# Optimization experiments

Measured on AMD Instinct MI355X. Metric: run time of the kernel, lower is better.

Reference implementation:

```python
"""Hybrid bidirectional encoder trunk (2 layers), conditioned by adaLN, applied to two request groups with shared weights.

Inputs:
  x_prompt (BATCH, SEQ, D_MODEL), x_sample (DEC_BATCH, DEC_SEQ, D_MODEL)
  c_prompt (BATCH, D_MODEL), c_sample (DEC_BATCH, D_MODEL)   per-sequence conditioning vectors
  weights (shared by both groups)
Outputs: (y_prompt (BATCH, SEQ, D_MODEL), y_sample (DEC_BATCH, DEC_SEQ, D_MODEL))

Layer l even: [short gated conv (A) || Conformer conv module (B)] -> SwiGLU FFN
Layer l odd : [chunked spatial-gating MLP (C) || Fourier mixing (D)] -> SwiGLU FFN
Each sub-layer: x = x + gate * f(RMSNorm(x) * (1 + scale) + shift), (shift, scale, gate) from c.
"""
import jax, jax.numpy as jnp
from jax import lax

D_MODEL = 1024
BATCH = 8
SEQ = 8192
DEPTH = 2
DEC_BATCH = 2
DEC_SEQ = 16384

N_EVEN = (DEPTH + 1) // 2
N_ODD = DEPTH // 2
D_A = 512
D_B = 512
K_A = 3
K_B = 31
D_C = 768
H_C = 6
DH_C = D_C // H_C
CHUNK = 128
D_D = 256
G_D = 4
DG_D = D_D // G_D
D_FF = ((8 * D_MODEL // 3 + 255) // 256) * 256
N_MOD = 6
EPS = 1e-6


def rmsnorm(x, g):
    x32 = x.astype(jnp.float32)
    y = x32 * lax.rsqrt(jnp.mean(x32 * x32, axis=-1, keepdims=True) + EPS)
    return y.astype(x.dtype) * g


def layernorm(x, g, b):
    x32 = x.astype(jnp.float32)
    mu = jnp.mean(x32, axis=-1, keepdims=True)
    var = jnp.mean(jnp.square(x32 - mu), axis=-1, keepdims=True)
    y = (x32 - mu) * lax.rsqrt(var + EPS)
    return y.astype(x.dtype) * g + b


def depthwise_conv(x, w):
    k, ch = w.shape
    return lax.conv_general_dilated(
        x, w[:, None, :].astype(x.dtype), window_strides=(1,), padding=[(k // 2, k // 2)],
        dimension_numbers=("NWC", "WIO", "NWC"), feature_group_count=ch)


def mixer_ab(h, w_in, conv_a, conv_b_w, conv_b_b, ln_g, ln_b, w_out):
    p = h @ w_in
    a_b, a_c, a_x, b_val, b_gate = jnp.split(
        p, [D_A, 2 * D_A, 3 * D_A, 3 * D_A + D_B], axis=-1)
    y_a = a_b * depthwise_conv(a_c * a_x, conv_a)
    g = b_val * jax.nn.sigmoid(b_gate)
    z = depthwise_conv(g, conv_b_w) + conv_b_b
    y_b = jax.nn.silu(layernorm(z, ln_g, ln_b))
    return jnp.concatenate([y_a, y_b], axis=-1) @ w_out


def mixer_cd(h, w_in, ln_g, ln_b, w_s, b_s, w_out):
    bsz, s, _ = h.shape
    p = h @ w_in
    u, v, f = jnp.split(p, [D_C, 2 * D_C], axis=-1)
    v = layernorm(v, ln_g, ln_b)
    vc = v.reshape(bsz, s // CHUNK, CHUNK, H_C, DH_C)
    sv = jnp.einsum('hpq,bnqhd->bnphd', w_s, vc) + b_s.T[None, None, :, :, None]
    y_c = u * sv.reshape(bsz, s, D_C)
    fg = f.reshape(bsz, s, G_D, DG_D).astype(jnp.float32)
    y_d = jnp.fft.fftn(fg, axes=(1, 3), norm="ortho").real.astype(h.dtype).reshape(bsz, s, D_D)
    return jnp.concatenate([y_c, y_d], axis=-1) @ w_out


def swiglu(h, w_in, w_out):
    gate, up = jnp.split(h @ w_in, 2, axis=-1)
    return (jax.nn.silu(gate) * up) @ w_out


def trunk(x, c, ada_w, ada_b, mix_norm_g, ffn_norm_g,
          ab_w_in, ab_conv_a, ab_conv_b_w, ab_conv_b_b, ab_ln_g, ab_ln_b, ab_w_out,
          cd_w_in, cd_ln_g, cd_ln_b, cd_w_s, cd_b_s, cd_w_out,
          ffn_w_in, ffn_w_out, final_g):
    sc = jax.nn.silu(c)
    for l in range(DEPTH):
        mod = (sc @ ada_w[l] + ada_b[l])[:, None, :]
        sh1, sc1, g1, sh2, sc2, g2 = jnp.split(mod, N_MOD, axis=-1)
        h = rmsnorm(x, mix_norm_g[l]) * (1 + sc1) + sh1
        if l % 2 == 0:
            i = l // 2
            m = mixer_ab(h, ab_w_in[i], ab_conv_a[i], ab_conv_b_w[i], ab_conv_b_b[i],
                         ab_ln_g[i], ab_ln_b[i], ab_w_out[i])
        else:
            i = l // 2
            m = mixer_cd(h, cd_w_in[i], cd_ln_g[i], cd_ln_b[i], cd_w_s[i], cd_b_s[i], cd_w_out[i])
        x = x + g1 * m
        h = rmsnorm(x, ffn_norm_g[l]) * (1 + sc2) + sh2
        x = x + g2 * swiglu(h, ffn_w_in[l], ffn_w_out[l])
    return rmsnorm(x, final_g)


def setup_inputs(seed: int = 0) -> dict:
    key = jax.random.key(seed)
    ks = jax.random.split(key, 32)
    f32 = jnp.float32
    D = D_MODEL

    def nrm(k, shape, scale):
        return jax.random.normal(k, shape, f32) * scale

    return {
        "x_prompt": nrm(ks[0], (BATCH, SEQ, D), 1.0),
        "x_sample": nrm(ks[1], (DEC_BATCH, DEC_SEQ, D), 1.0),
        "c_prompt": nrm(ks[2], (BATCH, D), 1.0),
        "c_sample": nrm(ks[3], (DEC_BATCH, D), 1.0),
        "ada_w": nrm(ks[4], (DEPTH, D, N_MOD * D), D ** -0.5),
        "ada_b": nrm(ks[5], (DEPTH, N_MOD * D), 0.02),
        "mix_norm_g": 1.0 + nrm(ks[6], (DEPTH, D), 0.02),
        "ffn_norm_g": 1.0 + nrm(ks[7], (DEPTH, D), 0.02),
        "ab_w_in": nrm(ks[8], (N_EVEN, D, 3 * D_A + 2 * D_B), D ** -0.5),
        "ab_conv_a": nrm(ks[9], (N_EVEN, K_A, D_A), K_A ** -0.5),
        "ab_conv_b_w": nrm(ks[10], (N_EVEN, K_B, D_B), K_B ** -0.5),
        "ab_conv_b_b": nrm(ks[11], (N_EVEN, D_B), 0.02),
        "ab_ln_g": 1.0 + nrm(ks[12], (N_EVEN, D_B), 0.02),
        "ab_ln_b": nrm(ks[13], (N_EVEN, D_B), 0.02),
        "ab_w_out": nrm(ks[14], (N_EVEN, D_A + D_B, D), (D_A + D_B) ** -0.5),
        "cd_w_in": nrm(ks[15], (N_ODD, D, 2 * D_C + D_D), D ** -0.5),
        "cd_ln_g": 1.0 + nrm(ks[16], (N_ODD, D_C), 0.02),
        "cd_ln_b": nrm(ks[17], (N_ODD, D_C), 0.02),
        "cd_w_s": nrm(ks[18], (N_ODD, H_C, CHUNK, CHUNK), CHUNK ** -0.5),
        "cd_b_s": nrm(ks[19], (N_ODD, H_C, CHUNK), 0.02),
        "cd_w_out": nrm(ks[20], (N_ODD, D_C + D_D, D), (D_C + D_D) ** -0.5),
        "ffn_w_in": nrm(ks[21], (DEPTH, D, 2 * D_FF), D ** -0.5),
        "ffn_w_out": nrm(ks[22], (DEPTH, D_FF, D), D_FF ** -0.5),
        "final_g": 1.0 + nrm(ks[23], (D,), 0.02),
    }


def reference(x_prompt, x_sample, c_prompt, c_sample, ada_w, ada_b, mix_norm_g, ffn_norm_g,
              ab_w_in, ab_conv_a, ab_conv_b_w, ab_conv_b_b, ab_ln_g, ab_ln_b, ab_w_out,
              cd_w_in, cd_ln_g, cd_ln_b, cd_w_s, cd_b_s, cd_w_out,
              ffn_w_in, ffn_w_out, final_g):
    y_prompt = trunk(x_prompt, c_prompt, ada_w, ada_b, mix_norm_g, ffn_norm_g,
                     ab_w_in, ab_conv_a, ab_conv_b_w, ab_conv_b_b, ab_ln_g, ab_ln_b, ab_w_out,
                     cd_w_in, cd_ln_g, cd_ln_b, cd_w_s, cd_b_s, cd_w_out,
                     ffn_w_in, ffn_w_out, final_g)
    y_sample = trunk(x_sample, c_sample, ada_w, ada_b, mix_norm_g, ffn_norm_g,
                     ab_w_in, ab_conv_a, ab_conv_b_w, ab_conv_b_b, ab_ln_g, ab_ln_b, ab_w_out,
                     cd_w_in, cd_ln_g, cd_ln_b, cd_w_s, cd_b_s, cd_w_out,
                     ffn_w_in, ffn_w_out, final_g)
    return (y_prompt, y_sample)
```

## Files before the change

### kernel.hip

```cpp
#include <hip/hip_runtime.h>
#include <hip/hip_cooperative_groups.h>
#include <cstdio>
namespace cg = cooperative_groups;

namespace pg8 {
#define PG8_LAS __attribute__((address_space(3)))
typedef unsigned short bf16_t;
typedef short bf16x8 __attribute__((ext_vector_type(8)));
typedef float f32x4 __attribute__((ext_vector_type(4)));
typedef unsigned u32x4 __attribute__((ext_vector_type(4)));
constexpr int BM = 256, BK = 64, HALF = 128, HTB = HALF * BK * 2  , STAGE_BYTES = 8 * HTB, NXCD = 8, WGM = 8;

__host__ __device__ __forceinline__ int lds_byte(int r, int c) { const int st = (r >> 4) * 2 + (c >> 5), rr = r & 15, cc = c & 31, ob = rr * 64 + cc * 2; return st * 1024 + (ob ^ (((ob >> 9) & 1) << 5)); }
__host__ __device__ __forceinline__ void stage_rc(int b, int& R, int& C) { const int st = b / 1024, sb = b % 1024, swz = sb ^ (((sb >> 9) & 1) << 5); R = (st >> 1) * 16 + swz / 64; C = (st & 1) * 32 + (swz % 64) / 2; }
__host__ __device__ __forceinline__ int perm32(int rho) { const int n = rho >> 4, i = rho & 15; return 8 * (i >> 2) + 4 * n + (i & 3); }

struct Unit { int pm, pn; };
struct Gemm { const bf16_t* A; const bf16_t* Bt; int M, N, K; size_t bseq; };
__device__ __forceinline__ int seq_of_pm(int pm) { return pm < 256 ? (pm >> 5) : 8 + ((pm - 256) >> 6); }

struct StaticOrder {
    int nM, nN, nwg, G, c;
    __host__ __device__ void init(int M, int N, int G_, int c_) { nM = M / BM; nN = N / BM; nwg = nM * nN; G = G_; c = c_; }
    __host__ __device__ bool next(int i, Unit& u) const {
// ... 61 lines not shown
            if (last && has_next) S.a_ready(nxt);
            PG8_LDB(B0, 0, 0); PG8_SCHED; PG8_LDA(At, 0, 0); PG8_STAGE(PG8_SA(1, 1), a1 + hstep, voffA);
            PG8_WAIT_L(8); PG8_BAR; PG8_WAIT_L(0); PG8_MMA(0, 0, At, B0); PG8_BAR; PG8_SCHED;
            PG8_LDB(B1, 0, 1); PG8_STAGE(PG8_SB(0, 0), b2, voffB);
            PG8_BAR; PG8_WAIT_L(0); PG8_MMA(0, 1, At, B1); PG8_BAR;
            PG8_LDA(At, 0, 1); PG8_STAGE(PG8_SA(0, 0), a2, voffA);
            PG8_BAR; PG8_WAIT_L(0); PG8_MMA(1, 0, At, B0); PG8_BAR; PG8_SCHED;
            PG8_STAGE(PG8_SB(0, 1), b2 + hstep, voffB);
            PG8_WAIT_V(6); PG8_BAR; PG8_MMA(1, 1, At, B1); PG8_BAR;
            PG8_LDB(B0, 1, 0); PG8_SCHED; PG8_LDA(At, 1, 0); PG8_STAGE(PG8_SA(0, 1), a2 + hstep, voffA);
            PG8_WAIT_L(8); PG8_BAR; PG8_WAIT_L(0); PG8_MMA(0, 0, At, B0); PG8_BAR; PG8_SCHED;
            PG8_LDB(B1, 1, 1); PG8_STAGE(PG8_SB(1, 0), b3, voffB);
            PG8_BAR; PG8_WAIT_L(0); PG8_MMA(0, 1, At, B1); PG8_BAR;
            PG8_LDA(At, 1, 1); PG8_STAGE(PG8_SA(1, 0), a3, voffA);
            PG8_BAR; PG8_WAIT_L(0); PG8_MMA(1, 0, At, B0); PG8_BAR; PG8_SCHED;
            PG8_STAGE(PG8_SB(1, 1), b3 + hstep, voffB);
            PG8_WAIT_V(6); PG8_BAR; PG8_MMA(1, 1, At, B1); PG8_BAR;
        }
        if constexpr (!Epi::AFTER_DRAIN) { E(acc, cur, wr, wc, fr, fq); S.done(cur); }
        if (!has_next) break;
#pragma unroll
        for (int a = 0; a < 2; ++a)
#pragma unroll
            for (int b = 0; b < 2; ++b)
#pragma unroll
                for (int m = 0; m < 4; ++m)
#pragma unroll
                    for (int n = 0; n < 2; ++n) acc[a][b][m][n] = (f32x4){0.f, 0.f, 0.f, 0.f};
        cur = nxt; cA = nA; cB = nB; ++ui;
    }
    PG8_WAIT_V(0);
    if (wr == 0) PG8_BAR;
    PG8_BAR;
    if constexpr (Epi::AFTER_DRAIN) { E.fused(acc, cur, wr, wc, fr, fq, lds, wid, lane); S.done(cur); }
#undef PG8_SA
#undef PG8_SB
#undef PG8_STAGE
#undef PG8_LDA
#undef PG8_LDB
#undef PG8_MMA
#undef PG8_WAIT_V
#undef PG8_WAIT_L
#undef PG8_BAR
#undef PG8_SCHED
}
}


using pg8::bf16_t; using pg8::bf16x8; using pg8::f32x4; using pg8::u32x4; using pg8::Unit;
typedef unsigned u32x2 __attribute__((ext_vector_type(2)));
#define LAS PG8_LAS
constexpr int T_TOK = 98304, T_P = 65536, DM = 1024, DFF = 2816;
constexpr int LDS_BYTES = 131072 + 16;
constexpr float EPSV = 1e-6f;

constexpr size_t WS_WAB_IN = 0;
constexpr size_t WS_WAB_OUT = WS_WAB_IN + (size_t)2560 * 1024 * 2;
constexpr size_t WS_WCD_IN = WS_WAB_OUT + (size_t)1024 * 1024 * 2;
constexpr size_t WS_WCD_OUT = WS_WCD_IN + (size_t)2048 * 1024 * 2;
constexpr size_t WS_WFFN_IN = WS_WCD_OUT + (size_t)1024 * 1024 * 2;
constexpr size_t WS_WFFN_OUT = WS_WFFN_IN + (size_t)2 * 5632 * 1024 * 2;
constexpr size_t WS_WS = WS_WFFN_OUT + (size_t)2 * 1024 * 2816 * 2;
constexpr size_t WS_MOD = WS_WS + (size_t)6 * 128 * 128 * 2;
constexpr size_t WS_DFT1 = WS_MOD + (size_t)2 * 10 * 6144 * 4;
constexpr size_t WS_DFT2A = WS_DFT1 + (size_t)256 * 256 * 2;
constexpr size_t WS_DFT2B = WS_DFT2A + (size_t)64 * 128 * 2;
constexpr size_t WS_H = WS_DFT2B + (size_t)128 * 256 * 2;
constexpr size_t WS_P = WS_H + (size_t)T_TOK * 1024 * 2;
constexpr size_t WS_Y1 = WS_P + (size_t)T_TOK * 2048 * 2;
constexpr size_t WS_RP = WS_P + (size_t)T_TOK * 2816 * 2;
constexpr size_t WS_BIAS = WS_RP + (size_t)4 * T_TOK * 16 * 4;
constexpr size_t WS_WF0 = WS_BIAS + (size_t)10 * (5632 + 2048 + 5632) * 4;
constexpr size_t WS_BAR = WS_WF0 + (size_t)10 * 5632 * 1024 * 2;
constexpr size_t WS_END = WS_BAR + 16384;
constexpr size_t DO_U = 0;
constexpr size_t DO_WCD = DO_U + (size_t)T_TOK * 1024 * 2;
constexpr size_t DO_WF1 = DO_WCD + (size_t)10 * 2048 * 1024 * 2;
constexpr size_t DO_END = DO_WF1 + (size_t)10 * 5632 * 1024 * 2;
static_assert(DO_END <= (size_t)T_TOK * 1024 * 4, "d_out scratch overflow");

#ifndef PROBE_SYNCS
#define PROBE_SYNCS 0
#endif
#ifndef PROBE_HOT
#define PROBE_HOT 0
#endif
#ifndef PROBE_MASK
#define PROBE_MASK 0
#endif
struct Params { const float* in[24]; float* out; unsigned char* ws; int ph_lo, ph_hi; };

__device__ __forceinline__ int tid_opaque() { int t = threadIdx.x; asm volatile("" : "+v"(t)); return t; }
__device__ __forceinline__ int seq_of(int row) { return row < T_P ? (row >> 13) : 8 + ((row - T_P) >> 14); }
__device__ __forceinline__ float bf2f(unsigned short b) { return __uint_as_float(((unsigned)b) << 16); }
__device__ __forceinline__ unsigned pk2(float lo, float hi) { return pg8::cvt_pk_bf16(lo, hi); }
__device__ __forceinline__ float sigm(float x) { return __builtin_amdgcn_rcpf(1.0f + __builtin_amdgcn_exp2f(-1.44269504f * x)); }
__device__ __forceinline__ float wave_sum(float v) {
#pragma unroll
    for (int o = 32; o >= 1; o >>= 1) v += __shfl_xor(v, o);
    return v;
}

template <int KIND> struct EpiAct {
    static constexpr bool PERM = true, AFTER_DRAIN = false;
    bf16_t* O; int ldc; const float* rowpart; const float* bias; int nbias;
    __device__ __forceinline__ void operator()(const f32x4 (&acc)[2][2][4][2], const Unit& u, int wr, int wc, int fr, int fq) const {
        asm volatile("" : "+v"(fr), "+v"(fq));
        const int row0 = u.pm * 256 + wr * 64 + fr;
        float rs[2][4]; f32x4 bv[2][2];
        if (rowpart) {
#pragma unroll
            for (int ai = 0; ai < 2; ++ai)
#pragma unroll
                for (int m = 0; m < 4; ++m) { const f32x4 pv = *(const f32x4*)(rowpart + (size_t)(row0 + ai * 128 + m * 16) * 16 + 4 * fq);
                    float ss = (pv[0] + pv[1]) + (pv[2] + pv[3]); ss += __shfl_xor(ss, 16); ss += __shfl_xor(ss, 32);
                    rs[ai][m] = __builtin_amdgcn_rsqf(ss * (1.0f / 1024.0f) + EPSV); }
            const float* bp = bias + (size_t)seq_of(u.pm * 256) * nbias + u.pn * 256 + wc * 32 + 8 * fq;
#pragma unroll
            for (int bj = 0; bj < 2; ++bj)
#pragma unroll
                for (int n = 0; n < 2; ++n) bv[bj][n] = *(const f32x4*)(bp + bj * 128 + 4 * n);
        } else {
#pragma unroll
            for (int ai = 0; ai < 2; ++ai)
#pragma unroll
                for (int m = 0; m < 4; ++m) rs[ai][m] = 1.0f;
#pragma unroll
            for (int bj = 0; bj < 2; ++bj)
#pragma unroll
                for (int n = 0; n < 2; ++n) bv[bj][n] = (f32x4){0.f, 0.f, 0.f, 0.f};
        }
        int mode, colbase;
        if (KIND == 2) { mode = 0; colbase = u.pn * 256; }
        else if (KIND == 1) { mode = 3; colbase = u.pn * 128; }
        else { if (u.pn < 2) { mode = 0; colbase = u.pn * 256; } else if (u.pn < 6) { mode = 1; colbase = 512 + (u.pn - 2) * 128; } else { mode = 2; colbase = 1024 + (u.pn - 6) * 128; } }
        const int col0 = colbase + wc * 32 + 8 * fq;
#pragma unroll
        for (int ai = 0; ai < 2; ++ai)
#pragma unroll
            for (int m = 0; m < 4; ++m) { bf16_t* rowp = O + (size_t)(row0 + ai * 128 + m * 16) * ldc + col0;
                const float sc = rs[ai][m];
                const f32x4 a0 = acc[ai][0][m][0] * sc + bv[0][0], a1 = acc[ai][0][m][1] * sc + bv[0][1], b0 = acc[ai][1][m][0] * sc + bv[1][0], b1 = acc[ai][1][m][1] * sc + bv[1][1];
                if (mode == 0) {
                    u32x4 w; w.x = pk2(a0[0], a0[1]); w.y = pk2(a0[2], a0[3]); w.z = pk2(a1[0], a1[1]); w.w = pk2(a1[2], a1[3]);
                    __builtin_nontemporal_store(w, (u32x4*)rowp);
                    w.x = pk2(b0[0], b0[1]); w.y = pk2(b0[2], b0[3]); w.z = pk2(b1[0], b1[1]); w.w = pk2(b1[2], b1[3]);
                    __builtin_nontemporal_store(w, (u32x4*)(rowp + 128));
                } else {
                    float r[8];
#pragma unroll
                    for (int j = 0; j < 4; ++j) {
                        if (mode == 1) { r[j] = a0[j] * b0[j]; r[4 + j] = a1[j] * b1[j]; }
                        else if (mode == 2) { r[j] = a0[j] * sigm(b0[j]); r[4 + j] = a1[j] * sigm(b1[j]); }
                        else { r[j] = a0[j] * sigm(a0[j]) * b0[j]; r[4 + j] = a1[j] * sigm(a1[j]) * b1[j]; } }
                    u32x4 w; w.x = pk2(r[0], r[1]); w.y = pk2(r[2], r[3]); w.z = pk2(r[4], r[5]); w.w = pk2(r[6], r[7]);
                    __builtin_nontemporal_store(w, (u32x4*)rowp); }
            }
    }
};
template <bool SRC_F32> struct EpiRes {
    static constexpr bool PERM = true, AFTER_DRAIN = false;
    const float* src0; const float* src1; bf16_t* X; const float* gate; float* rowpart;
    __device__ __forceinline__ void operator()(const f32x4 (&acc)[2][2][4][2], const Unit& u, int wr, int wc, int fr, int fq) const {
        asm volatile("" : "+v"(fr), "+v"(fq));
        const int rowl = wr * 64 + fr, col0 = u.pn * 256 + wc * 32 + 8 * fq, rbase = u.pm * 256;
        const int seq = seq_of(rbase);
// ... 288 lines not shown
            if (lane < 10) bo[(size_t)lane * N + n] = my;
        }
    }
    __syncthreads();
}

__device__ void phase_conv(const Params& p, unsigned char* smem) {
    const int tid = tid_opaque(), lane = tid & 63, wave = tid >> 6;
    const bf16_t* P0 = (const bf16_t*)(p.ws + WS_P);
    bf16_t* U = (bf16_t*)((unsigned char*)p.out + DO_U);
    bf16_t* gt = (bf16_t*)smem;
    float* zt = (float*)(smem + 94 * 1024);
    const float* wa = p.in[9];
    const float* wb = p.in[10];
    float w[31];
#pragma unroll
    for (int k = 0; k < 31; ++k) w[k] = wb[k * 512 + tid];
    const float bias = p.in[11][tid];
    float lg[8], lb[8];
#pragma unroll
    for (int i = 0; i < 8; ++i) { lg[i] = p.in[12][lane * 8 + i]; lb[i] = p.in[13][lane * 8 + i]; }
    for (int tile = blockIdx.x; tile < T_TOK / 64; tile += gridDim.x) {
        const int t0 = tile * 64, seq = seq_of(t0);
        const int s0 = seq < 8 ? seq * 8192 : T_P + (seq - 8) * 16384, s1 = s0 + (seq < 8 ? 8192 : 16384);
        for (int i = tid; i < 94 * 64; i += 512) { const int r = i >> 6, ch = i & 63, tok = t0 - 15 + r;
            u32x4 v = (u32x4){0u, 0u, 0u, 0u};
            if (tok >= s0 && tok < s1) v = *(const u32x4*)(P0 + (size_t)tok * 1536 + 1024 + ch * 8);
            *(u32x4*)(gt + r * 512 + ch * 8) = v; }
#pragma unroll 4
        for (int j = 0; j < 8; ++j) { const int i = tid + 512 * j, t = i >> 6, ch = i & 63, tok = t0 + t, c0 = ch * 8;
            const bf16_t* rp = P0 + (size_t)tok * 1536;
            const u32x4 ab = *(const u32x4*)(rp + c0), x0 = *(const u32x4*)(rp + 512 + c0);
            u32x4 xm = (u32x4){0u, 0u, 0u, 0u}, xp = (u32x4){0u, 0u, 0u, 0u};
            if (tok - 1 >= s0) xm = *(const u32x4*)(rp - 1536 + 512 + c0);
            if (tok + 1 < s1) xp = *(const u32x4*)(rp + 1536 + 512 + c0);
            const f32x4 w0a = *(const f32x4*)(wa + c0), w0b = *(const f32x4*)(wa + c0 + 4), w1a = *(const f32x4*)(wa + 512 + c0), w1b = *(const f32x4*)(wa + 512 + c0 + 4),
                        w2a = *(const f32x4*)(wa + 1024 + c0), w2b = *(const f32x4*)(wa + 1024 + c0 + 4);
            float r[8];
#pragma unroll
            for (int e = 0; e < 8; ++e) { const unsigned sh = (e & 1) * 16; const int q = e >> 1;
                const float fab = __uint_as_float((ab[q] >> sh) << 16), f0 = __uint_as_float((x0[q] >> sh) << 16), fm = __uint_as_float((xm[q] >> sh) << 16), fp = __uint_as_float((xp[q] >> sh) << 16);
                const float k0 = e < 4 ? w0a[e & 3] : w0b[e & 3], k1 = e < 4 ? w1a[e & 3] : w1b[e & 3], k2 = e < 4 ? w2a[e & 3] : w2b[e & 3];
                r[e] = fab * (k0 * fm + k1 * f0 + k2 * fp); }
            u32x4 o; o.x = pk2(r[0], r[1]); o.y = pk2(r[2], r[3]); o.z = pk2(r[4], r[5]); o.w = pk2(r[6], r[7]);
            *(u32x4*)(U + (size_t)tok * 1024 + c0) = o; }
        __syncthreads();
#pragma unroll 1
        for (int grp = 0; grp < 4; ++grp) {
            float g[46];
#pragma unroll
            for (int i = 0; i < 46; ++i) g[i] = bf2f(gt[(grp * 16 + i) * 512 + tid]);
#pragma unroll
            for (int t = 0; t < 16; ++t) { float a = bias;
#pragma unroll
                for (int k = 0; k < 31; ++k) a = fmaf(w[k], g[t + k], a);
                zt[t * 512 + tid] = a; }
            __syncthreads();
#pragma unroll
            for (int tt = 0; tt < 2; ++tt) { const int t = wave * 2 + tt;
                const f32x4 z0 = *(const f32x4*)(zt + t * 512 + lane * 8), z1 = *(const f32x4*)(zt + t * 512 + lane * 8 + 4);
                float s = (z0[0] + z0[1]) + (z0[2] + z0[3]) + (z1[0] + z1[1]) + (z1[2] + z1[3]);
                s = wave_sum(s); const float mu = s * (1.0f / 512.0f);
                const f32x4 d0 = z0 - mu, d1 = z1 - mu;
                float q = d0[0] * d0[0] + d0[1] * d0[1] + d0[2] * d0[2] + d0[3] * d0[3] + d1[0] * d1[0] + d1[1] * d1[1] + d1[2] * d1[2] + d1[3] * d1[3];
                q = wave_sum(q); const float rstd = __builtin_amdgcn_rsqf(q * (1.0f / 512.0f) + EPSV);
                float r[8];
#pragma unroll
                for (int e = 0; e < 8; ++e) { const float d = e < 4 ? d0[e & 3] : d1[e & 3]; const float y = d * rstd * lg[e] + lb[e]; r[e] = y * sigm(y); }
                u32x4 o; o.x = pk2(r[0], r[1]); o.y = pk2(r[2], r[3]); o.z = pk2(r[4], r[5]); o.w = pk2(r[6], r[7]);
                *(u32x4*)(U + (size_t)(t0 + grp * 16 + t) * 1024 + 512 + lane * 8) = o; }
            __syncthreads();
        }
    }
}

__device__ void phase_sg(const Params& p, unsigned char* smem) {
    const int tid = tid_opaque(), lane = tid & 63, wave = tid >> 6, fr = lane & 15, fq = lane >> 4;
    const bf16_t* P1 = (const bf16_t*)(p.ws + WS_P);
    bf16_t* U = (bf16_t*)((unsigned char*)p.out + DO_U);
    const bf16_t* Wsb = (const bf16_t*)(p.ws + WS_WS);
    float* st = (float*)smem;
    bf16_t* vnT = (bf16_t*)(smem + 1024);
    constexpr int PITCH = 136;
    for (int chunk = blockIdx.x; chunk < T_TOK / 128; chunk += gridDim.x) {
        const int t0 = chunk * 128;
#pragma unroll 1
        for (int half = 0; half < 2; ++half) {
            u32x4 av[8], bv[8];
#pragma unroll
            for (int tt = 0; tt < 8; ++tt) { const int q = wave * 16 + half * 8 + tt; const bf16_t* vp = P1 + (size_t)(t0 + q) * 2048 + 768;
                av[tt] = *(const u32x4*)(vp + lane * 8); bv[tt] = (u32x4){0u, 0u, 0u, 0u}; if (lane < 32) bv[tt] = *(const u32x4*)(vp + 512 + lane * 8); }
#pragma unroll
            for (int tt = 0; tt < 8; ++tt) { const int q = wave * 16 + half * 8 + tt; const u32x4 a = av[tt], b = bv[tt];
                float s = 0.f, ss = 0.f;
#pragma unroll
                for (int e = 0; e < 4; ++e) { const float x0 = __uint_as_float(a[e] << 16), x1 = __uint_as_float(a[e] & 0xffff0000u), y0 = __uint_as_float(b[e] << 16), y1 = __uint_as_float(b[e] & 0xffff0000u);
                    s += (x0 + x1) + (y0 + y1); ss += (x0 * x0 + x1 * x1) + (y0 * y0 + y1 * y1); }
                s = wave_sum(s); ss = wave_sum(ss);
                const float mu = s * (1.0f / 768.0f); const float var = ss * (1.0f / 768.0f) - mu * mu;
                if (lane == 0) { st[q * 2] = mu; st[q * 2 + 1] = __builtin_amdgcn_rsqf(fmaxf(var, 0.f) + EPSV); } }
        }
        __syncthreads();
        for (int h = 0; h < 6; ++h) {
            const int pp = wave * 16 + fr; const size_t tokoff = (size_t)(t0 + pp);
            bf16x8 wf[4];
#pragma unroll
            for (int kk = 0; kk < 4; ++kk) wf[kk] = *(const bf16x8*)(Wsb + (size_t)(h * 128 + pp) * 128 + kk * 32 + fq * 8);
            u32x2 uu[8];
#pragma unroll
            for (int mt = 0; mt < 8; ++mt) uu[mt] = *(const u32x2*)(P1 + tokoff * 2048 + h * 128 + mt * 16 + 4 * fq);
            const float bsv = p.in[19][h * 128 + pp];
            u32x4 va[4];
#pragma unroll
            for (int j = 0; j < 4; ++j) { const int item = tid + 512 * j, q = item & 127, dc = item >> 7; va[j] = *(const u32x4*)(P1 + (size_t)(t0 + q) * 2048 + 768 + h * 128 + dc * 8); }
#pragma unroll
            for (int j = 0; j < 4; ++j) { const int item = tid + 512 * j, q = item & 127, dc = item >> 7;
                const u32x4 a = va[j];
                const float mu = st[q * 2], rs = st[q * 2 + 1];
                const float* lg = p.in[16] + h * 128 + dc * 8; const float* lb = p.in[17] + h * 128 + dc * 8;
#pragma unroll
                for (int e = 0; e < 8; ++e) { const float x = (e & 1) ? __uint_as_float(a[e >> 1] & 0xffff0000u) : __uint_as_float(a[e >> 1] << 16);
                    const float y = (x - mu) * rs * lg[e] + lb[e];
                    vnT[(dc * 8 + e) * PITCH + q] = (bf16_t)(pk2(y, 0.f) & 0xffffu); } }
            __syncthreads();
#pragma unroll
            for (int mt = 0; mt < 8; ++mt) { f32x4 acc = (f32x4){0.f, 0.f, 0.f, 0.f};
#pragma unroll
                for (int kk = 0; kk < 4; ++kk) { const bf16x8 af = *(const bf16x8*)(vnT + (mt * 16 + fr) * PITCH + kk * 32 + fq * 8);
                    acc = __builtin_amdgcn_mfma_f32_16x16x32_bf16(af, wf[kk], acc, 0, 0, 0); }
                const int col = h * 128 + mt * 16 + 4 * fq;
                const u32x2 u2 = uu[mt];
                const float u0 = __uint_as_float(u2.x << 16), u1 = __uint_as_float(u2.x & 0xffff0000u), u2f = __uint_as_float(u2.y << 16), u3 = __uint_as_float(u2.y & 0xffff0000u);
                u32x2 o; o.x = pk2(u0 * (acc[0] + bsv), u1 * (acc[1] + bsv)); o.y = pk2(u2f * (acc[2] + bsv), u3 * (acc[3] + bsv));
                *(u32x2*)(U + tokoff * 1024 + col) = o; }
            __syncthreads();
        }
    }
}

__device__ void phase_fft1(const Params& p, unsigned char* smem) {
    const int tid = tid_opaque(), lane = tid & 63, wave = tid >> 6, fr = lane & 15, fq = lane >> 4;
    const bf16_t* P1 = (const bf16_t*)(p.ws + WS_P);
    bf16_t* Y1 = (bf16_t*)(p.ws + WS_Y1);
    const bf16_t* D1 = (const bf16_t*)(p.ws + WS_DFT1);
    bf16_t* BT = (bf16_t*)smem;
    constexpr int PITCH = 264;
    bf16x8 af[2][8];
#pragma unroll
    for (int i = 0; i < 2; ++i)
#pragma unroll
        for (int kk = 0; kk < 8; ++kk) af[i][kk] = *(const bf16x8*)(D1 + (size_t)(i * 128 + wave * 16 + fr) * 256 + kk * 32 + fq * 8);
    for (int u = blockIdx.x; u < 3072; u += gridDim.x) {
        int seq, rem, N2, tokbase;
        if (u < 2048) { seq = u >> 8; rem = u & 255; N2 = 64; tokbase = seq * 8192; } else { const int u2 = u - 2048; seq = 8 + (u2 >> 9); rem = u2 & 511; N2 = 128; tokbase = T_P + (seq - 8) * 16384; }
        const int b = rem >> 2, cblk = rem & 3;
#pragma unroll
        for (int j = 0; j < 4; ++j) { const int item = tid + 512 * j, a = item & 127, rest = item >> 7, part = rest >> 3, ch8 = rest & 7;
            const u32x4 v = *(const u32x4*)(P1 + (size_t)(tokbase + a * N2 + b) * 2048 + 1536 + part * 256 + cblk * 64 + ch8 * 8);
#pragma unroll
            for (int e = 0; e < 8; ++e) BT[(ch8 * 8 + e) * PITCH + part * 128 + a] = (bf16_t)((e & 1) ? (v[e >> 1] >> 16) : (v[e >> 1] & 0xffffu)); }
        __syncthreads();
        f32x4 acc[2][4];
#pragma unroll
        for (int i = 0; i < 2; ++i)
#pragma unroll
            for (int nt = 0; nt < 4; ++nt) acc[i][nt] = (f32x4){0.f, 0.f, 0.f, 0.f};
#pragma unroll
        for (int kk = 0; kk < 8; ++kk)
#pragma unroll
            for (int nt = 0; nt < 4; ++nt) { const bf16x8 bfr = *(const bf16x8*)(BT + (nt * 16 + fr) * PITCH + kk * 32 + fq * 8);
                acc[0][nt] = __builtin_amdgcn_mfma_f32_16x16x32_bf16(bfr, af[0][kk], acc[0][nt], 0, 0, 0);
                acc[1][nt] = __builtin_amdgcn_mfma_f32_16x16x32_bf16(bfr, af[1][kk], acc[1][nt], 0, 0, 0); }
        const int ka = wave * 16 + fr, S = N2 * 128;
        const float rev = (float)((ka * b) & (S - 1)) / (float)S; const float cw = __builtin_amdgcn_cosf(rev), sw = __builtin_amdgcn_sinf(rev);
        bf16_t* yp = Y1 + (size_t)(tokbase + ka * N2 + b) * 512 + cblk * 64 + 4 * fq;
#pragma unroll
        for (int nt = 0; nt < 4; ++nt) { const f32x4 yr = acc[0][nt], yi = acc[1][nt];
            const f32x4 zr = yr * cw + yi * sw, zi = yi * cw - yr * sw;
            u32x2 o; o.x = pk2(zr[0], zr[1]); o.y = pk2(zr[2], zr[3]); *(u32x2*)(yp + nt * 16) = o;
            o.x = pk2(zi[0], zi[1]); o.y = pk2(zi[2], zi[3]); *(u32x2*)(yp + 256 + nt * 16) = o; }
        __syncthreads();
    }
}
__device__ void phase_fft2(const Params& p, unsigned char* smem) {
    const int tid = tid_opaque(), lane = tid & 63, wave = tid >> 6, fr = lane & 15, fq = lane >> 4;
    const bf16_t* Y1 = (const bf16_t*)(p.ws + WS_Y1);
    bf16_t* U = (bf16_t*)((unsigned char*)p.out + DO_U);
    bf16_t* BT = (bf16_t*)smem;
    constexpr int PITCH = 264;
    for (int u = blockIdx.x; u < 5120; u += gridDim.x) {
        int seq, N2, tokbase, lg2; const bf16_t* D2;
        if (u < 4096) { seq = u >> 9; N2 = 64; lg2 = 6; tokbase = seq * 8192; D2 = (const bf16_t*)(p.ws + WS_DFT2A); } else { seq = 8 + ((u - 4096) >> 9); N2 = 128; lg2 = 7; tokbase = T_P + (seq - 8) * 16384; D2 = (const bf16_t*)(p.ws + WS_DFT2B); }
        const int rem = u & 511, ka = rem >> 2, cblk = rem & 3;
        const int nitems = N2 * 16;
        for (int item = tid; item < nitems; item += 512) { const int b = item & (N2 - 1), rest = item >> lg2, part = rest >> 3, ch8 = rest & 7;
            const u32x4 v = *(const u32x4*)(Y1 + (size_t)(tokbase + ka * N2 + b) * 512 + part * 256 + cblk * 64 + ch8 * 8);
#pragma unroll
            for (int e = 0; e < 8; ++e) BT[(ch8 * 8 + e) * PITCH + part * N2 + b] = (bf16_t)((e & 1) ? (v[e >> 1] >> 16) : (v[e >> 1] & 0xffffu)); }
        __syncthreads();
        const int nb = (N2 == 128) ? wave : (wave & 3), mt0 = (N2 == 128) ? 0 : 2 * (wave >> 2), nmt = (N2 == 128) ? 4 : 2, ksteps = N2 >> 4, K2 = 2 * N2;
        f32x4 acc[4];
#pragma unroll
        for (int i = 0; i < 4; ++i) acc[i] = (f32x4){0.f, 0.f, 0.f, 0.f};
        for (int kk = 0; kk < ksteps; ++kk) { const bf16x8 df = *(const bf16x8*)(D2 + (size_t)(nb * 16 + fr) * K2 + kk * 32 + fq * 8);
#pragma unroll
            for (int i = 0; i < 4; ++i) if (i < nmt) { const bf16x8 bfr = *(const bf16x8*)(BT + ((mt0 + i) * 16 + fr) * PITCH + kk * 32 + fq * 8);
                acc[i] = __builtin_amdgcn_mfma_f32_16x16x32_bf16(bfr, df, acc[i], 0, 0, 0); } }
        const float scale = (N2 == 128) ? 9.765625e-4f : 1.3810679e-3f;
        const int kb = nb * 16 + fr;
        bf16_t* up = U + (size_t)(tokbase + ka + 128 * kb) * 1024 + 768 + cblk * 64 + 4 * fq;
#pragma unroll
        for (int i = 0; i < 4; ++i) if (i < nmt) { const f32x4 y = acc[i] * scale; u32x2 o; o.x = pk2(y[0], y[1]); o.y = pk2(y[2], y[3]); *(u32x2*)(up + (mt0 + i) * 16) = o; }
        __syncthreads();
    }
}


#define XB_TMO      128
#define XB_XCNT(j)  (256  + 64 * (j))
#define XB_XSUB(j)  (1280 + 64 * (j))
#define XB_XGEN(j)  (2304 + 64 * (j))
#define XB_TOP      3328
#define XB_TOPGEN   3392
#define XCD_BAR_WORDS 3456
#define XB_SPIN_CAP (1u << 22)
__device__ __forceinline__ unsigned xb_ld(unsigned* p)              { return __hip_atomic_load(p, __ATOMIC_RELAXED, __HIP_MEMORY_SCOPE_AGENT); }
__device__ __forceinline__ unsigned xb_add(unsigned* p, unsigned v) { return __hip_atomic_fetch_add(p, v, __ATOMIC_RELAXED, __HIP_MEMORY_SCOPE_AGENT); }
__device__ __forceinline__ unsigned xb_xcc_id() { return (unsigned)__builtin_amdgcn_s_getreg((3 << 11) | 20) & 0xFu; }
#define XB_SPIN(cond, bar) do { unsigned _sp = 0; while (cond) { __builtin_amdgcn_s_sleep(1); \
    if ((++_sp & 255u) == 0u) { if (xb_ld(&(bar)[XB_TMO])) break; if (_sp > XB_SPIN_CAP) { atomicAdd(&(bar)[XB_TMO], 1u); break; } } } } while (0)
struct XcdBarrier { unsigned* bar; unsigned x; volatile LAS unsigned* st; };
__device__ __forceinline__ XcdBarrier xcd_barrier_post(unsigned* bar, volatile LAS unsigned* st) {
    XcdBarrier b; b.bar = bar; b.x = xb_xcc_id(); b.st = st;
    if (threadIdx.x == 0) (void)xb_add(&bar[XB_XCNT(b.x)], 1u);
    return b;
}
__device__ __forceinline__ void xcd_barrier_complete(unsigned* bar, unsigned x, unsigned& nloc, unsigned& nx) {
    const unsigned G = gridDim.x * gridDim.y * gridDim.z;
    unsigned sum, cnt, mine, sp = 0u;
    for (;;) {
        sum = 0u; cnt = 0u; mine = 0u;
#pragma unroll
        for (unsigned j = 0; j < 16; ++j) { const unsigned c = xb_ld(&bar[XB_XCNT(j)]); sum += c; cnt += (c > 0u) ? 1u : 0u; mine = (j == x) ? c : mine; }
        if (sum == G) break;
        __builtin_amdgcn_s_sleep(1);
        if ((++sp & 255u) == 0u) { if (xb_ld(&bar[XB_TMO])) break; if (sp > XB_SPIN_CAP) { atomicAdd(&bar[XB_TMO], 1u); break; } }
    }
    nloc = mine > 0u ? mine : 1u; nx = cnt > 0u ? cnt : 1u;
}
__device__ __forceinline__ void xcd_barrier(const XcdBarrier& b) {
    asm volatile("s_waitcnt vmcnt(0)" ::: "memory");
    __syncthreads();
    if (threadIdx.x == 0) {
        unsigned* bar = b.bar;
        __builtin_amdgcn_s_waitcnt(0);
        unsigned nloc = b.st[0], nx = b.st[1];
        if (nloc == 0u) { xcd_barrier_complete(bar, b.x, nloc, nx); b.st[0] = nloc; b.st[1] = nx; }
        const unsigned old = xb_add(&bar[XB_XSUB(b.x)], 1u);
        const unsigned gen = old / nloc;
        if (old + 1u == (gen + 1u) * nloc) {
            __builtin_amdgcn_fence(__ATOMIC_RELEASE, "agent");
            asm volatile("s_waitcnt vmcnt(0)" ::: "memory");
            const unsigned og = xb_add(&bar[XB_TOP], 1u);
            const unsigned tg = og / nx;
            if (og + 1u == (tg + 1u) * nx) xb_add(&bar[XB_TOPGEN], 1u);
            else XB_SPIN(xb_ld(&bar[XB_TOPGEN]) == tg, bar);
            __builtin_amdgcn_fence(__ATOMIC_ACQUIRE, "agent");
            xb_add(&bar[XB_XGEN(b.x)], 1u);
            asm volatile("s_waitcnt vmcnt(0)" ::: "memory");
        } else {
            XB_SPIN(xb_ld(&bar[XB_XGEN(b.x)]) == gen, bar);
            __builtin_amdgcn_fence(__ATOMIC_ACQUIRE, "agent");
            asm volatile("s_waitcnt vmcnt(0)" ::: "memory");
        }
    }
    __syncthreads();
}

__device__ __forceinline__ int opaque(int v) { int r; asm volatile("s_mov_b32 %0, %1" : "=s"(r) : "s"(v)); return r; }
__global__ void __launch_bounds__(512, 2) fwd_mega(Params p) {
    extern __shared__ __attribute__((aligned(16))) unsigned char smem[];
    cg::grid_group grid = cg::this_grid();
    LAS unsigned char* lds = (LAS unsigned char*)smem;
    unsigned char* ws = p.ws;
    const int lo = p.ph_lo, hi = p.ph_hi, G = gridDim.x, bid = blockIdx.x;
    const float* mod = (const float*)(ws + WS_MOD);
    bf16_t* H = (bf16_t*)(ws + WS_H);
    bf16_t* P = (bf16_t*)(ws + WS_P);
    float* out = p.out;
    bf16_t* U = (bf16_t*)((unsigned char*)p.out + DO_U);
    bf16_t* X = H;
    float* rowpart = (float*)(ws + WS_RP);
    const float* biasb = (const float*)(ws + WS_BIAS);
    bool first = true;
    volatile LAS unsigned* xst = (volatile LAS unsigned*)(lds + 131072);
    if (threadIdx.x == 0) { xst[0] = 0u; xst[1] = 0u; }
    __syncthreads();
    XcdBarrier xbar = xcd_barrier_post((unsigned*)(ws + WS_BAR), xst);
    int nseam = 0;
#if PROBE_SYNCS
    for (int i = 0; i < PROBE_SYNCS; ++i) grid.sync();
#endif
#pragma unroll 1
    for (int ph = lo; ph < hi; ++ph) {
        if (ph == 5 || ph == 8 || ph == 13) continue;
#if PROBE_MASK
        for (int rep = 0; rep < (((PROBE_MASK >> ph) & 1) ? 2 : 1); ++rep) {
#endif
        if (!first) { if (nseam == 0) grid.sync(); else xcd_barrier(xbar); ++nseam; }
        first = false;
        const int l = ph >= 8 ? 1 : 0;
        const float* modl = mod + (size_t)l * 61440;
        if (ph == 0) phase_prep(p, smem);
        else if (ph == 1) { phase_wscaled(p, smem); phase_bias(p, smem); phase_norm(p.in[0], p.in[1], mod, 1, 0, H); }
        else if (ph == 2) { pg8::Gemm g{H, (const bf16_t*)(ws + WS_WAB_IN), T_TOK, opaque(2560), opaque(1024), 0}; pg8::StaticOrder S; S.init(T_TOK, g.N, G, bid);
            EpiAct<0> E{P, 1536, nullptr, nullptr, 0}; pg8::gemm_phase<EpiAct<0>, pg8::StaticOrder>(lds, g, S, E); }
#if PROBE_HOT
        else if (ph == 3) { { struct HotOrder : pg8::StaticOrder { __device__ bool next(int i, Unit& u) const { if (!pg8::StaticOrder::next(i, u)) return false; u.pm = 0; u.pn = u.pn % PROBE_HOT; return true; } };
            pg8::Gemm g{H, (const bf16_t*)(ws + WS_WAB_IN), T_TOK, opaque(2560), opaque(1024), 0}; HotOrder S; S.init(T_TOK, g.N, G, bid);
            EpiAct<2> E{(bf16_t*)(ws + WS_END), 2560, nullptr, nullptr, 0}; pg8::gemm_phase<EpiAct<2>, HotOrder>(lds, g, S, E); }
            grid.sync(); phase_conv(p, smem); }
#else
        else if (ph == 3) phase_conv(p, smem);
#endif
        else if (ph == 4) { pg8::Gemm g{U, (const bf16_t*)(ws + WS_WAB_OUT), T_TOK, opaque(1024), opaque(1024), 0}; pg8::StaticOrder S; S.init(T_TOK, g.N, G, bid);
            EpiRes<true> E{p.in[0], p.in[1], X, mod + 2 * 1024, rowpart}; pg8::gemm_phase<EpiRes<true>, pg8::StaticOrder>(lds, g, S, E); }
        else if (ph == 7 || ph == 12 || ph == 15) {
            const bool ffn = (ph != 12);
            const bf16_t* A = ffn ? P : U;
            const bf16_t* Bt = ph == 12 ? (const bf16_t*)(ws + WS_WCD_OUT) : (const bf16_t*)(ws + WS_WFFN_OUT) + (size_t)l * 1024 * 2816;
            pg8::Gemm g{A, Bt, T_TOK, opaque(1024), opaque(ffn ? DFF : 1024), 0}; pg8::StaticOrder S; S.init(T_TOK, g.N, G, bid);
            const int ri = ph == 7 ? 1 : ph == 12 ? 2 : 3;
            EpiRes<false> E{nullptr, nullptr, X, modl + (ffn ? 5 : 2) * 1024, rowpart + (size_t)ri * T_TOK * 16};
            pg8::gemm_phase<EpiRes<false>, pg8::StaticOrder>(lds, g, S, E);
        }
        else if (ph == 6 || ph == 14) { const bf16_t* Bt = l == 0 ? (const bf16_t*)(ws + WS_WF0) : (const bf16_t*)((unsigned char*)p.out + DO_WF1);
            pg8::Gemm g{X, Bt, T_TOK, opaque(5632), opaque(1024), (size_t)5632 * 1024 * 2}; pg8::StaticOrder S; S.init(T_TOK, g.N, G, bid);
            EpiAct<1> E{P, DFF, rowpart + (size_t)(l == 0 ? 0 : 2) * T_TOK * 16, biasb + (l == 0 ? 0 : 56320 + 20480), 5632}; pg8::gemm_phase<EpiAct<1>, pg8::StaticOrder>(lds, g, S, E); }
        else if (ph == 9) { pg8::Gemm g{X, (const bf16_t*)((unsigned char*)p.out + DO_WCD), T_TOK, opaque(2048), opaque(1024), (size_t)2048 * 1024 * 2}; pg8::StaticOrder S; S.init(T_TOK, g.N, G, bid);
            EpiAct<2> E{P, 2048, rowpart + (size_t)1 * T_TOK * 16, biasb + 56320, 2048}; pg8::gemm_phase<EpiAct<2>, pg8::StaticOrder>(lds, g, S, E); }
        else if (ph == 10) { phase_sg(p, smem); __syncthreads(); phase_fft1(p, smem); }
        else if (ph == 11) phase_fft2(p, smem);
        else if (ph == 16) phase_final(out, X, rowpart + (size_t)3 * T_TOK * 16, p.in[23]);
#if PROBE_MASK
        }
#endif
    }
}

#ifndef N_LAUNCH_SPLIT
#define N_LAUNCH_SPLIT 0
#endif
extern "C" void kernel_launch(void* const* d_in, const int* in_sizes, int n_in, void* d_out, int out_size, void* d_ws, size_t ws_size, hipStream_t stream) {
    static int grid = 0;
    if (grid == 0) {
        if (n_in != 24 || ws_size < WS_END) { fprintf(stderr, "kernel_launch: unexpected n_in %d or ws_size %zu (need %zu)\n", n_in, ws_size, (size_t)WS_END); grid = -1; return; }
        int dev = 0, cus = 0, per_cu = 0;
        hipGetDevice(&dev);
        hipDeviceGetAttribute(&cus, hipDeviceAttributeMultiprocessorCount, dev);
        if (hipFuncSetAttribute((const void*)fwd_mega, hipFuncAttributeMaxDynamicSharedMemorySize, LDS_BYTES) != hipSuccess) { fprintf(stderr, "kernel_launch: hipFuncSetAttribute failed\n"); grid = -1; return; }
        if (hipOccupancyMaxActiveBlocksPerMultiprocessor(&per_cu, (const void*)fwd_mega, 512, LDS_BYTES) != hipSuccess || per_cu < 1) { fprintf(stderr, "kernel_launch: occupancy query says %d\n", per_cu); per_cu = 1; }
        (void)hipGetLastError();
        grid = cus;
        if (grid > 256) grid = 256;
    }
    if (grid < 0) return;
    Params p{};
    for (int i = 0; i < 24; ++i) p.in[i] = (const float*)d_in[i];
    p.out = (float*)d_out; p.ws = (unsigned char*)d_ws;
#if N_LAUNCH_SPLIT
    for (int ph = 0; ph < 17; ++ph) { p.ph_lo = ph; p.ph_hi = ph + 1; void* args[] = {&p};
        hipError_t e = hipLaunchCooperativeKernel((const void*)fwd_mega, dim3(grid), dim3(512), args, LDS_BYTES, stream);
        if (e != hipSuccess) { fprintf(stderr, "cooperative launch failed: %s (grid %d)\n", hipGetErrorString(e), grid); break; } }
#else
    if (hipMemsetAsync((char*)d_ws + WS_BAR, 0, 16384, stream) != hipSuccess) { fprintf(stderr, "kernel_launch: memset of barrier words failed\n"); return; }
    p.ph_lo = 0; p.ph_hi = 17; void* args[] = {&p};
    hipError_t e = hipLaunchCooperativeKernel((const void*)fwd_mega, dim3(grid), dim3(512), args, LDS_BYTES, stream);
    if (e != hipSuccess) fprintf(stderr, "cooperative launch failed: %s (grid %d)\n", hipGetErrorString(e), grid);
#endif
}
```

Measured before the change: 6.088 ms.

## Software-prefetch next iteration's global loads in spatial-gating and FFT phases

In phase_sg, the loads for the next head (weights, u values, bias, v tile) are issued right after the LDS barrier so they overlap the MFMA work of the current head. phase_fft1 and phase_fft2 likewise load the next work unit's tile into registers while the current unit is computed. The aim is to hide global-memory latency behind compute. The cost is higher register pressure, which may reduce occupancy. A PROBE_SG macro is also added that runs phase_sg twice, for timing only.

Measured after the change: 6.069 ms. About the same (-0.3%).

```diff
diff --git a/kernel.hip b/kernel.hip
--- a/kernel.hip
+++ b/kernel.hip
@@ -167,6 +167,9 @@
 #ifndef PROBE_SYNCS
 #define PROBE_SYNCS 0
 #endif
+#ifndef PROBE_SG
+#define PROBE_SG 0
+#endif
 #ifndef PROBE_HOT
 #define PROBE_HOT 0
 #endif
@@ -621,8 +624,17 @@
     float* st = (float*)smem;
     bf16_t* vnT = (bf16_t*)(smem + 1024);
     constexpr int PITCH = 136;
+    const int pp = wave * 16 + fr;
+#define SG_LOAD(h_, WF, UU, BS, VA) do { \
+        _Pragma("unroll") for (int kk = 0; kk < 4; ++kk) WF[kk] = *(const bf16x8*)(Wsb + (size_t)((h_) * 128 + pp) * 128 + kk * 32 + fq * 8); \
+        _Pragma("unroll") for (int mt = 0; mt < 8; ++mt) UU[mt] = *(const u32x2*)(P1 + (size_t)(t0 + pp) * 2048 + (h_) * 128 + mt * 16 + 4 * fq); \
+        BS = p.in[19][(h_) * 128 + pp]; \
+        _Pragma("unroll") for (int j = 0; j < 4; ++j) { const int item = tid + 512 * j, q = item & 127, dc = item >> 7; VA[j] = *(const u32x4*)(P1 + (size_t)(t0 + q) * 2048 + 768 + (h_) * 128 + dc * 8); } \
+    } while (0)
     for (int chunk = blockIdx.x; chunk < T_TOK / 128; chunk += gridDim.x) {
         const int t0 = chunk * 128;
+        bf16x8 wfN[4]; u32x2 uuN[8]; float bsN; u32x4 vaN[4];
+        SG_LOAD(0, wfN, uuN, bsN, vaN);
 #pragma unroll 1
         for (int half = 0; half < 2; ++half) {
             u32x4 av[8], bv[8];
@@ -640,18 +652,13 @@
                 if (lane == 0) { st[q * 2] = mu; st[q * 2 + 1] = __builtin_amdgcn_rsqf(fmaxf(var, 0.f) + EPSV); } }
         }
         __syncthreads();
+#pragma unroll
         for (int h = 0; h < 6; ++h) {
-            const int pp = wave * 16 + fr; const size_t tokoff = (size_t)(t0 + pp);
-            bf16x8 wf[4];
-#pragma unroll
-            for (int kk = 0; kk < 4; ++kk) wf[kk] = *(const bf16x8*)(Wsb + (size_t)(h * 128 + pp) * 128 + kk * 32 + fq * 8);
-            u32x2 uu[8];
-#pragma unroll
-            for (int mt = 0; mt < 8; ++mt) uu[mt] = *(const u32x2*)(P1 + tokoff * 2048 + h * 128 + mt * 16 + 4 * fq);
-            const float bsv = p.in[19][h * 128 + pp];
-            u32x4 va[4];
-#pragma unroll
-            for (int j = 0; j < 4; ++j) { const int item = tid + 512 * j, q = item & 127, dc = item >> 7; va[j] = *(const u32x4*)(P1 + (size_t)(t0 + q) * 2048 + 768 + h * 128 + dc * 8); }
+            bf16x8 wf[4]; u32x2 uu[8]; u32x4 va[4]; const float bsv = bsN;
+#pragma unroll
+            for (int i = 0; i < 4; ++i) { wf[i] = wfN[i]; va[i] = vaN[i]; }
+#pragma unroll
+            for (int i = 0; i < 8; ++i) uu[i] = uuN[i];
 #pragma unroll
             for (int j = 0; j < 4; ++j) { const int item = tid + 512 * j, q = item & 127, dc = item >> 7;
                 const u32x4 a = va[j];
@@ -662,6 +669,8 @@
                     const float y = (x - mu) * rs * lg[e] + lb[e];
                     vnT[(dc * 8 + e) * PITCH + q] = (bf16_t)(pk2(y, 0.f) & 0xffffu); } }
             __syncthreads();
+            if (h < 5) SG_LOAD(h + 1, wfN, uuN, bsN, vaN);
+            const size_t tokoff = (size_t)(t0 + pp);
 #pragma unroll
             for (int mt = 0; mt < 8; ++mt) { f32x4 acc = (f32x4){0.f, 0.f, 0.f, 0.f};
 #pragma unroll
@@ -675,6 +684,7 @@
             __syncthreads();
         }
     }
+#undef SG_LOAD
 }
 
 __device__ void phase_fft1(const Params& p, unsigned char* smem) {
@@ -689,16 +699,23 @@
     for (int i = 0; i < 2; ++i)
 #pragma unroll
         for (int kk = 0; kk < 8; ++kk) af[i][kk] = *(const bf16x8*)(D1 + (size_t)(i * 128 + wave * 16 + fr) * 256 + kk * 32 + fq * 8);
+#define F1_DECODE(u_, seq_, b_, cblk_, N2_, tokbase_) do { int rem_; \
+        if ((u_) < 2048) { seq_ = (u_) >> 8; rem_ = (u_) & 255; N2_ = 64; tokbase_ = seq_ * 8192; } else { const int u2_ = (u_) - 2048; seq_ = 8 + (u2_ >> 9); rem_ = u2_ & 511; N2_ = 128; tokbase_ = T_P + (seq_ - 8) * 16384; } \
+        b_ = rem_ >> 2; cblk_ = rem_ & 3; } while (0)
+#define F1_LOAD(u_, V) do { int seq_, b_, cblk_, N2_, tb_; F1_DECODE(u_, seq_, b_, cblk_, N2_, tb_); \
+        _Pragma("unroll") for (int j = 0; j < 4; ++j) { const int item = tid + 512 * j, a = item & 127, rest = item >> 7, part = rest >> 3, ch8 = rest & 7; \
+            V[j] = *(const u32x4*)(P1 + (size_t)(tb_ + a * N2_ + b_) * 2048 + 1536 + part * 256 + cblk_ * 64 + ch8 * 8); } } while (0)
+    u32x4 nx[4];
+    if ((int)blockIdx.x < 3072) F1_LOAD((int)blockIdx.x, nx);
     for (int u = blockIdx.x; u < 3072; u += gridDim.x) {
-        int seq, rem, N2, tokbase;
-        if (u < 2048) { seq = u >> 8; rem = u & 255; N2 = 64; tokbase = seq * 8192; } else { const int u2 = u - 2048; seq = 8 + (u2 >> 9); rem = u2 & 511; N2 = 128; tokbase = T_P + (seq - 8) * 16384; }
-        const int b = rem >> 2, cblk = rem & 3;
+        int seq, b, cblk, N2, tokbase; F1_DECODE(u, seq, b, cblk, N2, tokbase);
 #pragma unroll
         for (int j = 0; j < 4; ++j) { const int item = tid + 512 * j, a = item & 127, rest = item >> 7, part = rest >> 3, ch8 = rest & 7;
-            const u32x4 v = *(const u32x4*)(P1 + (size_t)(tokbase + a * N2 + b) * 2048 + 1536 + part * 256 + cblk * 64 + ch8 * 8);
+            const u32x4 v = nx[j];
 #pragma unroll
             for (int e = 0; e < 8; ++e) BT[(ch8 * 8 + e) * PITCH + part * 128 + a] = (bf16_t)((e & 1) ? (v[e >> 1] >> 16) : (v[e >> 1] & 0xffffu)); }
         __syncthreads();
+        if (u + (int)gridDim.x < 3072) F1_LOAD(u + (int)gridDim.x, nx);
         f32x4 acc[2][4];
 #pragma unroll
         for (int i = 0; i < 2; ++i)
@@ -720,6 +737,8 @@
             o.x = pk2(zi[0], zi[1]); o.y = pk2(zi[2], zi[3]); *(u32x2*)(yp + 256 + nt * 16) = o; }
         __syncthreads();
     }
+#undef F1_LOAD
+#undef F1_DECODE
 }
 __device__ void phase_fft2(const Params& p, unsigned char* smem) {
     const int tid = tid_opaque(), lane = tid & 63, wave = tid >> 6, fr = lane & 15, fq = lane >> 4;
@@ -727,16 +746,26 @@
     bf16_t* U = (bf16_t*)((unsigned char*)p.out + DO_U);
     bf16_t* BT = (bf16_t*)smem;
     constexpr int PITCH = 264;
+#define F2_DECODE(u_, N2_, lg2_, tokbase_, ka_, cblk_) do { \
+        if ((u_) < 4096) { N2_ = 64; lg2_ = 6; tokbase_ = ((u_) >> 9) * 8192; } else { N2_ = 128; lg2_ = 7; tokbase_ = T_P + (((u_) - 4096) >> 9) * 16384; } \
+        const int rem_ = (u_) & 511; ka_ = rem_ >> 2; cblk_ = rem_ & 3; } while (0)
+#define F2_LOAD(u_, V) do { int N2_, lg2_, tb_, ka_, cblk_; F2_DECODE(u_, N2_, lg2_, tb_, ka_, cblk_); \
+        _Pragma("unroll") for (int j = 0; j < 4; ++j) { const int item = tid + 512 * j; if (item < N2_ * 16) { const int b = item & (N2_ - 1), rest = item >> lg2_, part = rest >> 3, ch8 = rest & 7; \
+            V[j] = *(const u32x4*)(Y1 + (size_t)(tb_ + ka_ * N2_ + b) * 512 + part * 256 + cblk_ * 64 + ch8 * 8); } } } while (0)
+    u32x4 nx[4];
+#pragma unroll
+    for (int j = 0; j < 4; ++j) nx[j] = (u32x4){0u, 0u, 0u, 0u};
+    if ((int)blockIdx.x < 5120) F2_LOAD((int)blockIdx.x, nx);
     for (int u = blockIdx.x; u < 5120; u += gridDim.x) {
-        int seq, N2, tokbase, lg2; const bf16_t* D2;
-        if (u < 4096) { seq = u >> 9; N2 = 64; lg2 = 6; tokbase = seq * 8192; D2 = (const bf16_t*)(p.ws + WS_DFT2A); } else { seq = 8 + ((u - 4096) >> 9); N2 = 128; lg2 = 7; tokbase = T_P + (seq - 8) * 16384; D2 = (const bf16_t*)(p.ws + WS_DFT2B); }
-        const int rem = u & 511, ka = rem >> 2, cblk = rem & 3;
-        const int nitems = N2 * 16;
-        for (int item = tid; item < nitems; item += 512) { const int b = item & (N2 - 1), rest = item >> lg2, part = rest >> 3, ch8 = rest & 7;
-            const u32x4 v = *(const u32x4*)(Y1 + (size_t)(tokbase + ka * N2 + b) * 512 + part * 256 + cblk * 64 + ch8 * 8);
-#pragma unroll
-            for (int e = 0; e < 8; ++e) BT[(ch8 * 8 + e) * PITCH + part * N2 + b] = (bf16_t)((e & 1) ? (v[e >> 1] >> 16) : (v[e >> 1] & 0xffffu)); }
-        __syncthreads();
+        int N2, lg2, tokbase, ka, cblk; F2_DECODE(u, N2, lg2, tokbase, ka, cblk);
+        const bf16_t* D2 = (N2 == 128) ? (const bf16_t*)(p.ws + WS_DFT2B) : (const bf16_t*)(p.ws + WS_DFT2A);
+#pragma unroll
+        for (int j = 0; j < 4; ++j) { const int item = tid + 512 * j; if (item < N2 * 16) { const int b = item & (N2 - 1), rest = item >> lg2, part = rest >> 3, ch8 = rest & 7;
+            const u32x4 v = nx[j];
+#pragma unroll
+            for (int e = 0; e < 8; ++e) BT[(ch8 * 8 + e) * PITCH + part * N2 + b] = (bf16_t)((e & 1) ? (v[e >> 1] >> 16) : (v[e >> 1] & 0xffffu)); } }
+        __syncthreads();
+        if (u + (int)gridDim.x < 5120) F2_LOAD(u + (int)gridDim.x, nx);
         const int nb = (N2 == 128) ? wave : (wave & 3), mt0 = (N2 == 128) ? 0 : 2 * (wave >> 2), nmt = (N2 == 128) ? 4 : 2, ksteps = N2 >> 4, K2 = 2 * N2;
         f32x4 acc[4];
 #pragma unroll
@@ -752,8 +781,9 @@
         for (int i = 0; i < 4; ++i) if (i < nmt) { const f32x4 y = acc[i] * scale; u32x2 o; o.x = pk2(y[0], y[1]); o.y = pk2(y[2], y[3]); *(u32x2*)(up + (mt0 + i) * 16) = o; }
         __syncthreads();
     }
-}
-
+#undef F2_LOAD
+#undef F2_DECODE
+}
 
 #define XB_TMO      128
 #define XB_XCNT(j)  (256  + 64 * (j))
@@ -878,7 +908,11 @@
             EpiAct<1> E{P, DFF, rowpart + (size_t)(l == 0 ? 0 : 2) * T_TOK * 16, biasb + (l == 0 ? 0 : 56320 + 20480), 5632}; pg8::gemm_phase<EpiAct<1>, pg8::StaticOrder>(lds, g, S, E); }
         else if (ph == 9) { pg8::Gemm g{X, (const bf16_t*)((unsigned char*)p.out + DO_WCD), T_TOK, opaque(2048), opaque(1024), (size_t)2048 * 1024 * 2}; pg8::StaticOrder S; S.init(T_TOK, g.N, G, bid);
             EpiAct<2> E{P, 2048, rowpart + (size_t)1 * T_TOK * 16, biasb + 56320, 2048}; pg8::gemm_phase<EpiAct<2>, pg8::StaticOrder>(lds, g, S, E); }
+#if PROBE_SG
+        else if (ph == 10) { phase_sg(p, smem); __syncthreads(); phase_sg(p, smem); __syncthreads(); phase_fft1(p, smem); }
+#else
         else if (ph == 10) { phase_sg(p, smem); __syncthreads(); phase_fft1(p, smem); }
+#endif
         else if (ph == 11) phase_fft2(p, smem);
         else if (ph == 16) phase_final(out, X, rowpart + (size_t)3 * T_TOK * 16, p.in[23]);
 #if PROBE_MASK
```
